# Kernel tuning notes

Measured on AMD Instinct MI355X. Metric: run time of the kernel, lower is better.

## Reference

```python
"""Hybrid streaming-encoder block: one DeepNorm post-LN layer with two parallel, gated token mixers.

Inputs:
  x          (BATCH, SEQ, D_MODEL) float32   frame features
  positions  (BATCH, SEQ) int32             absolute frame index (rotary phase of mixer B)
  weights    trunk-entry LayerNorm, per-layer stacked (leading DEPTH axis) parameters
Output:
  (BATCH, SEQ, D_MODEL) float32

Layer: h <- LN(alpha*h + W_out(sig(g_A)*P_A(A(h)*silu(z_A)) + sig(g_B)*P_B(B(h)*silu(z_B))))
  A: chunked attention, each frame sees its own chunk + 8 previous chunks, learned clipped
     relative-position bias per head (streaming Conformer / U2).
  B: multi-head latent attention (low-rank q and kv, decoupled shared rotary key), chunk-causal.
"""
import jax, jax.numpy as jnp
from jax import lax

D_MODEL = 1024
BATCH = 4
SEQ = 8192
DEPTH = 1

CHUNK = 64

A_HEADS = 8
A_HEAD_DIM = 64
A_WIDTH = A_HEADS * A_HEAD_DIM
A_LEFT_CHUNKS = 8
A_BAND = (A_LEFT_CHUNKS + 1) * CHUNK
REL_CLIP = 128

B_HEADS = 8
B_NOPE_DIM = 64
B_ROPE_DIM = 32
B_QK_DIM = B_NOPE_DIM + B_ROPE_DIM
B_V_DIM = 64
B_WIDTH = B_HEADS * B_V_DIM
Q_LORA = 256
KV_LORA = 128
ROPE_THETA = 10000.0
Q_BLOCK = 128

DEEPNORM_ALPHA = (2 * DEPTH) ** 0.25
DEEPNORM_BETA = (8 * DEPTH) ** -0.25
LN_EPS = 1e-5
RMS_EPS = 1e-6
NEG_INF = -1e30

IN_SPLITS = (A_WIDTH, A_WIDTH, A_WIDTH, A_WIDTH,
             Q_LORA, KV_LORA, B_ROPE_DIM, B_WIDTH,
             D_MODEL, D_MODEL)
IN_COLS = sum(IN_SPLITS)


def _split_points():
    pts, acc = [], 0
    for w in IN_SPLITS[:-1]:
        acc += w
        pts.append(acc)
    return pts


def layer_norm(x, g, b):
    xf = x.astype(jnp.float32)
    mu = jnp.mean(xf, axis=-1, keepdims=True)
    var = jnp.mean(jnp.square(xf - mu), axis=-1, keepdims=True)
    return ((xf - mu) * lax.rsqrt(var + LN_EPS) * g.astype(jnp.float32) + b.astype(jnp.float32)).astype(x.dtype)


def rms_norm(x, g):
    xf = x.astype(jnp.float32)
    return (xf * lax.rsqrt(jnp.mean(jnp.square(xf), axis=-1, keepdims=True) + RMS_EPS) * g.astype(jnp.float32)).astype(x.dtype)


def rope(x, positions):
    half = x.shape[-1] // 2
    inv_freq = ROPE_THETA ** (-jnp.arange(half, dtype=jnp.float32) / half)
    ang = positions.astype(jnp.float32)[..., None] * inv_freq
    cos = jnp.cos(ang)[:, :, None, :]
    sin = jnp.sin(ang)[:, :, None, :]
    x1 = x[..., :half].astype(jnp.float32)
    x2 = x[..., half:].astype(jnp.float32)
    return jnp.concatenate([x1 * cos - x2 * sin, x2 * cos + x1 * sin], axis=-1).astype(x.dtype)


def chunked_relpos_attention(q, k, v, rel_bias):
    B, S, H, Dh = q.shape
    n_chunks = S // CHUNK
    pad = A_LEFT_CHUNKS * CHUNK
    k_pad = jnp.pad(k, ((0, 0), (pad, 0), (0, 0), (0, 0)))
    v_pad = jnp.pad(v, ((0, 0), (pad, 0), (0, 0), (0, 0)))
    rel = jnp.clip(jnp.arange(CHUNK)[:, None] + pad - jnp.arange(A_BAND)[None, :], -REL_CLIP, REL_CLIP) + REL_CLIP
    bias = jnp.transpose(rel_bias[rel], (2, 0, 1)).astype(jnp.float32)
    scale = Dh ** -0.5

    def one_chunk(c):
        start = c * CHUNK
        qc = lax.dynamic_slice_in_dim(q, start, CHUNK, axis=1)
        kc = lax.dynamic_slice_in_dim(k_pad, start, A_BAND, axis=1)
        vc = lax.dynamic_slice_in_dim(v_pad, start, A_BAND, axis=1)
        s = jnp.einsum('bqhd,bkhd->bhqk', qc, kc).astype(jnp.float32) * scale + bias
        valid = (start - pad + jnp.arange(A_BAND)) >= 0
        s = jnp.where(valid[None, None, None, :], s, NEG_INF)
        p = jax.nn.softmax(s, axis=-1).astype(vc.dtype)
        return jnp.einsum('bhqk,bkhd->bqhd', p, vc)

    out = lax.map(one_chunk, jnp.arange(n_chunks))
    return jnp.transpose(out, (1, 0, 2, 3, 4)).reshape(B, S, H, Dh)


def chunk_causal_attention(q, k, v):
    B, S, H, Dqk = q.shape
    n_blocks = S // Q_BLOCK
    scale = Dqk ** -0.5
    key_chunk = jnp.arange(S) // CHUNK

    def one_block(i):
        start = i * Q_BLOCK
        qb = lax.dynamic_slice_in_dim(q, start, Q_BLOCK, axis=1)
        s = jnp.einsum('bqhd,bkhd->bhqk', qb, k).astype(jnp.float32) * scale
        q_chunk = (start + jnp.arange(Q_BLOCK)) // CHUNK
        mask = key_chunk[None, :] <= q_chunk[:, None]
        s = jnp.where(mask[None, None], s, NEG_INF)
        p = jax.nn.softmax(s, axis=-1).astype(v.dtype)
        return jnp.einsum('bhqk,bkhd->bqhd', p, v)

    out = lax.map(one_block, jnp.arange(n_blocks))
    return jnp.transpose(out, (1, 0, 2, 3, 4)).reshape(B, S, H, v.shape[-1])


def setup_inputs(seed: int = 0) -> dict:
    key = jax.random.key(seed)
    ks = jax.random.split(key, 16)
    f32 = jnp.float32
    nrm = lambda k, shape, s: jax.random.normal(k, shape, f32) * s
    return {
        "x": jax.random.normal(ks[0], (BATCH, SEQ, D_MODEL), f32),
        "positions": jnp.broadcast_to(jnp.arange(SEQ, dtype=jnp.int32), (BATCH, SEQ)),
        "ln_in_g": 1.0 + nrm(ks[1], (D_MODEL,), 0.01),
        "ln_in_b": nrm(ks[2], (D_MODEL,), 0.01),
        "w_in": nrm(ks[3], (DEPTH, D_MODEL, IN_COLS), D_MODEL ** -0.5),
        "b_in": nrm(ks[4], (DEPTH, IN_COLS), 0.01),
        "q_norm_g": 1.0 + nrm(ks[5], (DEPTH, Q_LORA), 0.01),
        "kv_norm_g": 1.0 + nrm(ks[6], (DEPTH, KV_LORA), 0.01),
        "w_uq": nrm(ks[7], (DEPTH, Q_LORA, B_HEADS * B_QK_DIM), Q_LORA ** -0.5),
        "w_ukv": nrm(ks[8], (DEPTH, KV_LORA, B_HEADS * (B_NOPE_DIM + B_V_DIM)), KV_LORA ** -0.5),
        "rel_bias": nrm(ks[9], (DEPTH, 2 * REL_CLIP + 1, A_HEADS), 0.2),
        "w_proj_a": nrm(ks[10], (DEPTH, A_WIDTH, D_MODEL), A_WIDTH ** -0.5 * DEEPNORM_BETA),
        "w_proj_b": nrm(ks[11], (DEPTH, B_WIDTH, D_MODEL), B_WIDTH ** -0.5 * DEEPNORM_BETA),
        "w_out": nrm(ks[12], (DEPTH, D_MODEL, D_MODEL), D_MODEL ** -0.5 * DEEPNORM_BETA),
        "ln_post_g": 1.0 + nrm(ks[13], (DEPTH, D_MODEL), 0.01),
        "ln_post_b": nrm(ks[14], (DEPTH, D_MODEL), 0.01),
    }


def reference(x, positions, ln_in_g, ln_in_b, w_in, b_in, q_norm_g, kv_norm_g, w_uq, w_ukv,
              rel_bias, w_proj_a, w_proj_b, w_out, ln_post_g, ln_post_b):
    B, S, _ = x.shape
    h = layer_norm(x, ln_in_g, ln_in_b)
    pts = _split_points()
    for l in range(DEPTH):
        proj = h @ w_in[l] + b_in[l]
        a_q, a_k, a_v, a_z, b_cq, b_ckv, b_kr, b_z, g_a, g_b = jnp.split(proj, pts, axis=-1)

        ya = chunked_relpos_attention(a_q.reshape(B, S, A_HEADS, A_HEAD_DIM),
                                      a_k.reshape(B, S, A_HEADS, A_HEAD_DIM),
                                      a_v.reshape(B, S, A_HEADS, A_HEAD_DIM), rel_bias[l])
        ya = (ya.reshape(B, S, A_WIDTH) * jax.nn.silu(a_z)) @ w_proj_a[l]

        cq = rms_norm(b_cq, q_norm_g[l])
        qb = (cq @ w_uq[l]).reshape(B, S, B_HEADS, B_QK_DIM)
        q_full = jnp.concatenate([qb[..., :B_NOPE_DIM], rope(qb[..., B_NOPE_DIM:], positions)], axis=-1)
        ckv = rms_norm(b_ckv, kv_norm_g[l])
        kv = (ckv @ w_ukv[l]).reshape(B, S, B_HEADS, B_NOPE_DIM + B_V_DIM)
        k_pe = rope(b_kr[:, :, None, :], positions)
        k_full = jnp.concatenate([kv[..., :B_NOPE_DIM],
                                  jnp.broadcast_to(k_pe, (B, S, B_HEADS, B_ROPE_DIM))], axis=-1)
        yb = chunk_causal_attention(q_full, k_full, kv[..., B_NOPE_DIM:])
        yb = (yb.reshape(B, S, B_WIDTH) * jax.nn.silu(b_z)) @ w_proj_b[l]

        mixed = jax.nn.sigmoid(g_a) * ya + jax.nn.sigmoid(g_b) * yb
        out = mixed @ w_out[l]
        h = layer_norm(DEEPNORM_ALPHA * h + out, ln_post_g[l], ln_post_b[l])
    return h
```

## Files before the change

### kernel.hip

```cpp
#include <hip/hip_runtime.h>
#include <hip/hip_cooperative_groups.h>
#include <cstdio>
#include <cstdint>
namespace cg = cooperative_groups;

#ifndef ONE_LAUNCH
#define ONE_LAUNCH 1
#endif

#define LAS __attribute__((address_space(3)))
typedef unsigned short bf16_t;
typedef short bf16x8 __attribute__((ext_vector_type(8)));
typedef short s16x4 __attribute__((ext_vector_type(4)));
typedef float f32x2 __attribute__((ext_vector_type(2)));
typedef float f32x4 __attribute__((ext_vector_type(4)));
typedef float f32x16 __attribute__((ext_vector_type(16)));
typedef unsigned u32x2 __attribute__((ext_vector_type(2)));
typedef unsigned u32x4 __attribute__((ext_vector_type(4)));

constexpr int NTOK = 32768, DMOD = 1024, SEQ = 8192;
constexpr int INC = 5024, INCP = 5120;
constexpr int C_AQ = 0, C_AK = 512, C_AV = 1024, C_AZ = 1536, C_CQ = 2048, C_CKV = 2304, C_KR = 2432, C_BZ = 2560, C_GA = 3072, C_GB = 4096;
constexpr float LOG2E = 1.4426950408889634f;
constexpr float C2A = 0.125f * LOG2E;
constexpr float C2B = 0.10206207261596575f * LOG2E;
constexpr float ALPHA = 1.189207115002721f;
constexpr float LN_EPS = 1e-5f, RMS_EPS = 1e-6f;

constexpr size_t MiB = 1u << 20;
constexpr size_t WS_BIAS = 1 * MiB;
constexpr size_t WS_STAT = 2 * MiB;
constexpr size_t WS_RS = 2 * MiB + 512 * 1024;
constexpr size_t WS_WUQ = 3 * MiB;
constexpr size_t WS_WUKV = 3 * MiB + 512 * 1024;
constexpr size_t WS_WP = 4 * MiB;
constexpr size_t WS_WOUT = 6 * MiB;
constexpr size_t WS_CS = 8 * MiB;
constexpr size_t WS_WIN = 12 * MiB;
constexpr size_t WS_KPE = 22 * MiB;
constexpr size_t WS_HB = 24 * MiB;
constexpr size_t WS_QB = 24 * MiB;
constexpr size_t WS_KB = 88 * MiB;
constexpr size_t WS_VB = 120 * MiB;
constexpr size_t WS_MIX = 88 * MiB;
constexpr size_t WS_PROJ = 152 * MiB;
constexpr size_t WS_PART = 24 * MiB;
constexpr size_t WS_END = 472 * MiB;

__device__ __forceinline__ unsigned cvt_pk_bf16(float lo, float hi) { unsigned r; asm volatile("v_cvt_pk_bf16_f32 %0, %1, %2" : "=v"(r) : "v"(lo), "v"(hi)); return r; }
__device__ __forceinline__ float bf_lo(unsigned w) { return __uint_as_float(w << 16); }
__device__ __forceinline__ float bf_hi(unsigned w) { return __uint_as_float(w & 0xffff0000u); }
__device__ __forceinline__ float bf1(bf16_t b) { return __uint_as_float(((unsigned)b) << 16); }
__device__ __forceinline__ float wave_sum(float v) {
#pragma unroll
    for (int o = 1; o < 64; o <<= 1) v += __shfl_xor(v, o);
    return v;
}
__device__ __forceinline__ float sigmoidf_(float x) { return __builtin_amdgcn_rcpf(1.0f + __builtin_amdgcn_exp2f(-x * LOG2E)); }
#define LDS_WAIT() asm volatile("s_waitcnt lgkmcnt(0)" ::: "memory")

namespace pg8 {
constexpr int BM = 256, BK = 64, HALF = 128, HTB = HALF * BK * 2, STAGE_BYTES = 8 * HTB, NXCD = 8, WGM = 8;
__host__ __device__ __forceinline__ int lds_byte(int r, int c) { const int st = (r >> 4) * 2 + (c >> 5), rr = r & 15, cc = c & 31, ob = rr * 64 + cc * 2; return st * 1024 + (ob ^ (((ob >> 9) & 1) << 5)); }
__host__ __device__ __forceinline__ void stage_rc(int b, int& R, int& C) { const int st = b / 1024, sb = b % 1024, swz = sb ^ (((sb >> 9) & 1) << 5); R = (st >> 1) * 16 + swz / 64; C = (st & 1) * 32 + (swz % 64) / 2; }
__host__ __device__ __forceinline__ int perm32(int rho) { const int n = rho >> 4, i = rho & 15; return 8 * (i >> 2) + 4 * n + (i & 3); }

struct Unit { int pm, pn; };
struct Gemm { const bf16_t* A; const bf16_t* Bt; int M, N, K, lda, ldb; };

struct StaticOrder {
    int nM, nN, nwg, G, c;
    __device__ void init(int M, int N, int G_, int c_) { nM = M / BM; nN = N / BM; nwg = nM * nN; G = G_; c = c_; }
    __device__ bool next(int i, Unit& u) const {
        const long L = (long)i * G + c; if (L >= nwg) return false;
        int wgid = (int)L; { const int q = nwg / NXCD, r = nwg % NXCD, xcd = wgid % NXCD, off = wgid / NXCD; wgid = (xcd < r ? xcd * (q + 1) : r * (q + 1) + (xcd - r) * q) + off; }
        const int nig = WGM * nN, gid = wgid / nig, fm = gid * WGM, gsz = (nM - fm) < WGM ? (nM - fm) : WGM;
        u.pm = fm + ((wgid % nig) % gsz); u.pn = (wgid % nig) / gsz; return true;
    }
};

typedef f32x4 Acc[2][2][4][2];

struct EpiProj {
    static constexpr bool PERM = true; static constexpr int MID_T = -1;
    bf16_t* O; const float* bias;
    __device__ __forceinline__ void mid(Acc&, const Unit&, int, int, int, int) const {}
    __device__ __forceinline__ void operator()(const Acc& acc, const Unit& u, int wr, int wc, int fr, int fq) const {
        const int row0 = u.pm * BM + wr * 64 + fr; const int col0 = u.pn * BM + wc * 32 + 8 * fq;
        const float sc = (u.pn < 2) ? C2A : 1.0f;
        const int actm = (u.pn >= 12) ? 2 : ((u.pn == 6 || u.pn == 7 || u.pn == 10 || u.pn == 11) ? 1 : 0);
        f32x4 bv[2][2];
#pragma unroll
        for (int bj = 0; bj < 2; ++bj)
#pragma unroll
            for (int n = 0; n < 2; ++n) bv[bj][n] = *(const f32x4*)(bias + col0 + bj * HALF + 4 * n);
#pragma unroll
        for (int ai = 0; ai < 2; ++ai)
#pragma unroll
            for (int m = 0; m < 4; ++m) { bf16_t* rowp = O + (size_t)(row0 + ai * HALF + m * 16) * INCP + col0;
#pragma unroll
                for (int bj = 0; bj < 2; ++bj) { f32x4 v0 = (acc[ai][bj][m][0] + bv[bj][0]) * sc, v1 = (acc[ai][bj][m][1] + bv[bj][1]) * sc;
                    if (actm) {
#pragma unroll
                        for (int j = 0; j < 4; ++j) { const float s0 = sigmoidf_(v0[j]), s1 = sigmoidf_(v1[j]); v0[j] = (actm == 2) ? s0 : v0[j] * s0; v1[j] = (actm == 2) ? s1 : v1[j] * s1; } }
                    u32x4 w; w.x = cvt_pk_bf16(v0[0], v0[1]); w.y = cvt_pk_bf16(v0[2], v0[3]); w.z = cvt_pk_bf16(v1[0], v1[1]); w.w = cvt_pk_bf16(v1[2], v1[3]);
                    *(u32x4*)(rowp + bj * HALF) = w; } }
    }
};
struct EpiKV {
    static constexpr bool PERM = true; static constexpr int MID_T = -1;
    bf16_t* KBp; bf16_t* VBp; const float* rs;
    __device__ __forceinline__ void mid(Acc&, const Unit&, int, int, int, int) const {}
    __device__ __forceinline__ void operator()(const Acc& acc, const Unit& u, int wr, int wc, int fr, int fq) const {
        const int row0 = u.pm * BM + wr * 64 + fr; int colt = u.pn * BM; bf16_t* base = KBp; if (colt >= 512) { base = VBp; colt -= 512; }
        const int col0 = colt + wc * 32 + 8 * fq;
#pragma unroll
        for (int ai = 0; ai < 2; ++ai)
#pragma unroll
            for (int m = 0; m < 4; ++m) { const int row = row0 + ai * HALF + m * 16; bf16_t* rowp = base + (size_t)row * 512 + col0;
#pragma unroll
                for (int bj = 0; bj < 2; ++bj) { const f32x4 v0 = acc[ai][bj][m][0], v1 = acc[ai][bj][m][1];
                    u32x4 w; w.x = cvt_pk_bf16(v0[0], v0[1]); w.y = cvt_pk_bf16(v0[2], v0[3]); w.z = cvt_pk_bf16(v1[0], v1[1]); w.w = cvt_pk_bf16(v1[2], v1[3]);
                    *(u32x4*)(rowp + bj * HALF) = w; } }
    }
};
struct EpiQ {
    static constexpr bool PERM = false; static constexpr int MID_T = -1;
    bf16_t* QBp; const float* rs; const float* cs;
    __device__ __forceinline__ void mid(Acc&, const Unit&, int, int, int, int) const {}
    __device__ __forceinline__ void operator()(const Acc& acc, const Unit& u, int wr, int wc, int fr, int fq) const {
        const int row0 = u.pm * BM + wr * 64 + fr;
#pragma unroll
        for (int bj = 0; bj < 2; ++bj) { const int cb = u.pn * BM + bj * HALF + wc * 32; const bool rope = ((cb >> 5) % 3) == 2;
#pragma unroll
            for (int ai = 0; ai < 2; ++ai)
#pragma unroll
                for (int m = 0; m < 4; ++m) { const int row = row0 + ai * HALF + m * 16;
                    f32x4 x1 = acc[ai][bj][m][0] * C2B, x2 = acc[ai][bj][m][1] * C2B;
                    if (rope) { const f32x4 cv = *(const f32x4*)(cs + (size_t)row * 32 + 4 * fq), sv = *(const f32x4*)(cs + (size_t)row * 32 + 16 + 4 * fq);
                        const f32x4 o1 = x1 * cv - x2 * sv, o2 = x2 * cv + x1 * sv; x1 = o1; x2 = o2; }
                    u32x2 w1, w2; w1.x = cvt_pk_bf16(x1[0], x1[1]); w1.y = cvt_pk_bf16(x1[2], x1[3]); w2.x = cvt_pk_bf16(x2[0], x2[1]); w2.y = cvt_pk_bf16(x2[2], x2[3]);
                    bf16_t* p = QBp + (size_t)row * 768 + cb + 4 * fq;
                    *(u32x2*)p = w1; *(u32x2*)(p + 16) = w2;
                    asm volatile("" ::: "memory"); } }
    }
};
template <int SECOND> struct EpiMix {
    static constexpr bool PERM = true; static constexpr int MID_T = -1;
    bf16_t* MIXp; const bf16_t* PROJp;
    __device__ __forceinline__ void mid(Acc&, const Unit&, int, int, int, int) const {}
    __device__ __forceinline__ void operator()(const Acc& acc, const Unit& u, int wr, int wc, int fr, int fq) const {
        const int row0 = u.pm * BM + wr * 64 + fr; const int col0 = u.pn * BM + wc * 32 + 8 * fq;
#pragma unroll
        for (int ai = 0; ai < 2; ++ai)
#pragma unroll
            for (int m = 0; m < 4; ++m) { const size_t row = (size_t)(row0 + ai * HALF + m * 16); const bf16_t* rowp = PROJp + row * INCP + col0 + (SECOND ? C_GB : C_GA);
#pragma unroll
                for (int bj = 0; bj < 2; ++bj) { const u32x4 gt = *(const u32x4*)(rowp + bj * HALF); u32x4 pv = (u32x4){0u, 0u, 0u, 0u};
                    if (SECOND) pv = *(const u32x4*)(MIXp + row * DMOD + col0 + bj * HALF);
                    float o[8];
#pragma unroll
                    for (int j = 0; j < 4; ++j) { o[2 * j] = bf_lo(pv[j]) + acc[ai][bj][m][j >> 1][(j & 1) * 2] * bf_lo(gt[j]); o[2 * j + 1] = bf_hi(pv[j]) + acc[ai][bj][m][j >> 1][(j & 1) * 2 + 1] * bf_hi(gt[j]); }
                    u32x4 w; w.x = cvt_pk_bf16(o[0], o[1]); w.y = cvt_pk_bf16(o[2], o[3]); w.z = cvt_pk_bf16(o[4], o[5]); w.w = cvt_pk_bf16(o[6], o[7]);
                    *(u32x4*)(MIXp + row * DMOD + col0 + bj * HALF) = w; }
                asm volatile("" ::: "memory"); }
    }
};
struct EpiOut {
    static constexpr bool PERM = false; static constexpr int MID_T = -1;
    float* Y; const float* X; const float* stat; const float* g; const float* b; float* part;
    __device__ __forceinline__ void mid(Acc&, const Unit&, int, int, int, int) const {}
    __device__ __forceinline__ void operator()(const Acc& acc, const Unit& u, int wr, int wc, int fr, int fq) const {
        const int row0 = u.pm * BM + wr * 64 + fr; const int col0 = u.pn * BM + wc * 32 + 4 * fq;
        f32x4 gv[2][2], bv[2][2];
#pragma unroll
        for (int bj = 0; bj < 2; ++bj)
#pragma unroll
            for (int n = 0; n < 2; ++n) { gv[bj][n] = *(const f32x4*)(g + col0 + bj * HALF + n * 16) * ALPHA; bv[bj][n] = *(const f32x4*)(b + col0 + bj * HALF + n * 16) * ALPHA; }
#pragma unroll
        for (int ai = 0; ai < 2; ++ai)
#pragma unroll
            for (int m = 0; m < 4; ++m) { const size_t row = (size_t)(row0 + ai * HALF + m * 16); const f32x2 st = *(const f32x2*)(stat + 2 * row); const size_t off = row * DMOD + col0;
                float s1 = 0.f, s2 = 0.f;
#pragma unroll
                for (int bj = 0; bj < 2; ++bj)
#pragma unroll
                    for (int n = 0; n < 2; ++n) { const f32x4 xv = *(const f32x4*)(X + off + bj * HALF + n * 16);
                        const f32x4 o = ((xv - st.x) * st.y) * gv[bj][n] + bv[bj][n] + acc[ai][bj][m][n];
                        s1 += (o[0] + o[1]) + (o[2] + o[3]); s2 += (o[0] * o[0] + o[1] * o[1]) + (o[2] * o[2] + o[3] * o[3]);
                        *(f32x4*)(Y + off + bj * HALF + n * 16) = o; }
                s1 += __shfl_xor(s1, 16); s1 += __shfl_xor(s1, 32); s2 += __shfl_xor(s2, 16); s2 += __shfl_xor(s2, 32);
                if (fq == 0) *(f32x2*)(part + row * 32 + (u.pn * 4 + wc) * 2) = (f32x2){s1, s2};
                asm volatile("" ::: "memory"); }
    }
};

template <class Epi, bool ALIGN_EPI = true, bool SP2 = true>
__device__ __forceinline__ void gemm_phase(LAS unsigned char* lds, const Gemm g, const StaticOrder& S, const Epi& E) {
    const int tid = threadIdx.x, wid = __builtin_amdgcn_readfirstlane(tid >> 6), lane = tid & 63, wr = wid >> 2, wc = wid & 3, fr = lane & 15, fq = lane >> 4;
    const int K = g.K, nt = K / BK;
    unsigned voffA[2], voffB[2];
#pragma unroll
    for (int i = 0; i < 2; ++i) { int R, C; stage_rc(tid * 16 + i * 8192, R, C); const int Rb = Epi::PERM ? ((R & ~31) + perm32(R & 31)) : R;
        voffA[i] = (unsigned)(R * g.lda + C) * 2u; voffB[i] = (unsigned)(Rb * g.ldb + C) * 2u; }
    const size_t kstep = (size_t)(BK * 2);
    const size_t hsA = (size_t)HALF * g.lda * 2, hsB = (size_t)HALF * g.ldb * 2;
    const size_t tsA = 2 * hsA, tsB = 2 * hsB;
    const unsigned ldsw = (unsigned)wid * 1024u;
    const int aoff = lds_byte(wr * 64 + fr, fq * 8), boff = lds_byte(wc * 32 + fr, fq * 8);
#define PG8_SA(b, h) (((b) * 2 + (h)) * HTB)
#define PG8_SB(b, h) ((4 + (b) * 2 + (h)) * HTB)
#define PG8_STAGE(bufoff, gbase, voff) do { _Pragma("unroll") for (int _i = 0; _i < 2; ++_i) \
        __builtin_amdgcn_global_load_lds((const unsigned*)((const char*)(gbase) + (voff)[_i]), (LAS unsigned*)(lds + (bufoff) + ldsw + _i * 8192), 16, 0, 0); } while (0)
#define PG8_LDA(dst, b, h) do { _Pragma("unroll") for (int m = 0; m < 4; ++m) _Pragma("unroll") for (int k = 0; k < 2; ++k) dst[m][k] = *(const LAS bf16x8*)(lds + PG8_SA(b, h) + aoff + m * 2048 + k * 1024); } while (0)
#define PG8_LDB(dst, b, h) do { _Pragma("unroll") for (int n = 0; n < 2; ++n) _Pragma("unroll") for (int k = 0; k < 2; ++k) dst[n][k] = *(const LAS bf16x8*)(lds + PG8_SB(b, h) + boff + n * 2048 + k * 1024); } while (0)
#define PG8_MMA(ai, bj, At, Bt) do { __builtin_amdgcn_s_setprio(1); _Pragma("unroll") for (int m = 0; m < 4; ++m) _Pragma("unroll") for (int n = 0; n < 2; ++n) _Pragma("unroll") for (int k = 0; k < 2; ++k) \
        acc[ai][bj][m][n] = __builtin_amdgcn_mfma_f32_16x16x32_bf16(Bt[n][k], At[m][k], acc[ai][bj][m][n], 0, 0, 0); __builtin_amdgcn_s_setprio(0); } while (0)
#define PG8_WAIT_V(n) asm volatile("s_waitcnt vmcnt(" #n ")" ::: "memory")
#define PG8_WAIT_L(n) asm volatile("s_waitcnt lgkmcnt(" #n ")" ::: "memory")
#define PG8_BAR __builtin_amdgcn_s_barrier()
#define PG8_SCHED __builtin_amdgcn_sched_barrier(0)
    Unit cur, nxt; int ui = 0;
    if (!S.next(0, cur)) return;
    Acc acc;
#pragma unroll
    for (int a = 0; a < 2; ++a)
#pragma unroll
        for (int b = 0; b < 2; ++b)
#pragma unroll
            for (int m = 0; m < 4; ++m)
#pragma unroll
                for (int n = 0; n < 2; ++n) acc[a][b][m][n] = (f32x4){0.f, 0.f, 0.f, 0.f};
    bf16x8 At[4][2], B0[2][2], B1[2][2];
    const char* cA = (const char*)g.A + (size_t)cur.pm * tsA; const char* cB = (const char*)g.Bt + (size_t)cur.pn * tsB;
    if constexpr (SP2) {
        PG8_STAGE(PG8_SB(0, 0), cB, voffB); PG8_STAGE(PG8_SB(0, 1), cB + hsB, voffB); PG8_STAGE(PG8_SA(0, 0), cA, voffA); PG8_STAGE(PG8_SA(0, 1), cA + hsA, voffA);
        if (wr == 1) PG8_BAR;
        PG8_WAIT_V(2); PG8_BAR;
        PG8_STAGE(PG8_SB(1, 0), cB + kstep, voffB); PG8_STAGE(PG8_SA(1, 0), cA + kstep, voffA); PG8_STAGE(PG8_SB(1, 1), cB + hsB + kstep, voffB);
        PG8_WAIT_V(6); PG8_BAR;
    }
    for (;;) {
        const bool has_next = S.next(ui + 1, nxt);
        const char* nA = has_next ? (const char*)g.A + (size_t)nxt.pm * tsA : cA; const char* nB = has_next ? (const char*)g.Bt + (size_t)nxt.pn * tsB : cB;
#pragma unroll 1
        for (int t = 0; t < nt; t += 2) {
            const bool last = (t == nt - 2);
            const char* a1 = cA + (size_t)(t + 1) * kstep;
            const char* a2 = last ? nA : cA + (size_t)(t + 2) * kstep; const char* b2 = last ? nB : cB + (size_t)(t + 2) * kstep;
            const char* a3 = a2 + kstep; const char* b3 = b2 + kstep;
            if constexpr (Epi::MID_T >= 0) { if (t == Epi::MID_T) E.mid(acc, cur, wr, wc, fr, fq); }
            PG8_LDB(B0, 0, 0); PG8_LDB(B1, 0, 1); PG8_SCHED; PG8_LDA(At, 0, 0); PG8_STAGE(PG8_SA(1, 1), a1 + hsA, voffA);
            PG8_WAIT_V(8); PG8_WAIT_L(0); PG8_BAR; PG8_MMA(0, 0, At, B0); PG8_MMA(0, 1, At, B1); PG8_BAR; PG8_SCHED;
            PG8_LDA(At, 0, 1); PG8_STAGE(PG8_SB(0, 0), b2, voffB); PG8_STAGE(PG8_SB(0, 1), b2 + hsB, voffB); PG8_STAGE(PG8_SA(0, 0), a2, voffA);
            PG8_WAIT_V(8); PG8_WAIT_L(0); PG8_BAR; PG8_MMA(1, 0, At, B0); PG8_MMA(1, 1, At, B1); PG8_BAR; PG8_SCHED;
            PG8_LDB(B0, 1, 0); PG8_LDB(B1, 1, 1); PG8_SCHED; PG8_LDA(At, 1, 0); PG8_STAGE(PG8_SA(0, 1), a2 + hsA, voffA);
            PG8_WAIT_V(8); PG8_WAIT_L(0); PG8_BAR; PG8_MMA(0, 0, At, B0); PG8_MMA(0, 1, At, B1); PG8_BAR; PG8_SCHED;
            PG8_LDA(At, 1, 1); PG8_STAGE(PG8_SB(1, 0), b3, voffB); PG8_STAGE(PG8_SB(1, 1), b3 + hsB, voffB); PG8_STAGE(PG8_SA(1, 0), a3, voffA);
            PG8_WAIT_V(8); PG8_WAIT_L(0); PG8_BAR; PG8_MMA(1, 0, At, B0); PG8_MMA(1, 1, At, B1); PG8_BAR; PG8_SCHED;
        }
        if constexpr (ALIGN_EPI) { if (wr == 0) PG8_BAR; }
        E(acc, cur, wr, wc, fr, fq);
        if (!has_next) break;
#pragma unroll
        for (int a = 0; a < 2; ++a)
#pragma unroll
            for (int b = 0; b < 2; ++b)
#pragma unroll
                for (int m = 0; m < 4; ++m)
#pragma unroll
                    for (int n = 0; n < 2; ++n) acc[a][b][m][n] = (f32x4){0.f, 0.f, 0.f, 0.f};
        cur = nxt; cA = nA; cB = nB; ++ui;
        if constexpr (ALIGN_EPI) { if (wr == 1) PG8_BAR; }
    }
    PG8_WAIT_V(0);
    if constexpr (!ALIGN_EPI) { if (wr == 0) PG8_BAR; }
    PG8_BAR;
#undef PG8_SA
#undef PG8_SB
#undef PG8_STAGE
#undef PG8_LDA
#undef PG8_LDB
#undef PG8_MMA
#undef PG8_WAIT_V
#undef PG8_WAIT_L
#undef PG8_BAR
#undef PG8_SCHED
}
}

namespace att {
constexpr int KOFF = 0, KSLOT = 12288, VOFF = 24576, VSLOT = 8192, WSF = 40960, OST = 43008, TAB = 75776, LDS_END = 77824;
constexpr float THR = 8.0f;
__device__ __forceinline__ int crow(int r, int hi) { return (r & 3) + 8 * (r >> 2) + 4 * hi; }
typedef short v4i16_t __attribute__((ext_vector_type(4)));
__device__ __forceinline__ s16x4 vtr(const LAS char* p) { return __builtin_bit_cast(s16x4, __builtin_amdgcn_ds_read_tr16_b64_v4i16((LAS v4i16_t*)p)); }

struct Ptrs { const bf16_t* PROJ; const bf16_t* QB; const bf16_t* KB; const bf16_t* VB; const bf16_t* KPE; bf16_t* YAB; const float* relb; };

__device__ __forceinline__ float max3_(float a, float b, float c) { return fmaxf(fmaxf(a, b), c); }
__device__ __forceinline__ float xhalf_max(float v) { auto rr = __builtin_amdgcn_permlane32_swap(__float_as_uint(v), __float_as_uint(v), false, false); return fmaxf(__uint_as_float(rr[0]), __uint_as_float(rr[1])); }
__device__ __forceinline__ float xhalf_sum(float v) { auto rr = __builtin_amdgcn_permlane32_swap(__float_as_uint(v), __float_as_uint(v), false, false); return __uint_as_float(rr[0]) + __uint_as_float(rr[1]); }

template <int MODE, bool DO_Q, bool DO_S>
__device__ __forceinline__ void att_step(const LAS char* kb, const LAS char* vp, const bf16x8 (&qr)[MODE ? 6 : 4], f32x16& pc0, f32x16& pc1, f32x16& pn0, f32x16& pn1, f32x16& o0, f32x16& o1,
                                         float& l_run, float nm, int dt, int ql, int hi, const LAS float* tab) {
    constexpr int ND0 = MODE ? 6 : 4;
    if (DO_Q) {
        if (MODE == 0) {
            if (dt >= 3) { const float bc = nm + tab[256];
#pragma unroll
                for (int r = 0; r < 16; ++r) { pn0[r] = bc; pn1[r] = bc; } }
            else {
#pragma unroll
                for (int r = 0; r < 16; ++r) { const int d0_ = 64 * dt + ql - crow(r, hi); const int i0 = (d0_ < 128 ? d0_ : 128) + 128; const int d1_ = d0_ - 32; const int i1 = (d1_ < 128 ? d1_ : 128) + 128;
                    pn0[r] = nm + tab[i0]; pn1[r] = nm + tab[i1]; } }
        } else {
#pragma unroll
            for (int r = 0; r < 16; ++r) { pn0[r] = nm; pn1[r] = nm; } }
#pragma unroll
        for (int d0 = 0; d0 < ND0; ++d0) {
            const bf16x8 a0 = *(const LAS bf16x8*)(kb + d0 * 2048), a1 = *(const LAS bf16x8*)(kb + d0 * 2048 + 512);
            pn0 = __builtin_amdgcn_mfma_f32_32x32x16_bf16(a0, qr[d0], pn0, 0, 0, 0);
            pn1 = __builtin_amdgcn_mfma_f32_32x32x16_bf16(a1, qr[d0], pn1, 0, 0, 0);
        }
    }
    if (DO_S) {
        float s0 = 0.f;
#pragma unroll
        for (int r = 0; r < 16; ++r) { pc0[r] = __builtin_amdgcn_exp2f(pc0[r]); pc1[r] = __builtin_amdgcn_exp2f(pc1[r]); s0 += pc0[r]; s0 += pc1[r]; }
        l_run += s0;
        u32x4 pw[4];
#pragma unroll
        for (int j = 0; j < 4; ++j) { pw[0][j] = cvt_pk_bf16(pc0[2 * j], pc0[2 * j + 1]); pw[1][j] = cvt_pk_bf16(pc0[8 + 2 * j], pc0[9 + 2 * j]);
            pw[2][j] = cvt_pk_bf16(pc1[2 * j], pc1[2 * j + 1]); pw[3][j] = cvt_pk_bf16(pc1[8 + 2 * j], pc1[9 + 2 * j]); }
#pragma unroll
        for (int ks = 0; ks < 4; ++ks) {
            const s16x4 l0 = vtr(vp + ks * 1024), h0 = vtr(vp + ks * 1024 + 512), l1 = vtr(vp + 4096 + ks * 1024), h1 = vtr(vp + 4096 + ks * 1024 + 512);
            const bf16x8 b0 = (bf16x8){l0[0], l0[1], l0[2], l0[3], h0[0], h0[1], h0[2], h0[3]}, b1 = (bf16x8){l1[0], l1[1], l1[2], l1[3], h1[0], h1[1], h1[2], h1[3]};
            const bf16x8 pa = __builtin_bit_cast(bf16x8, pw[ks]);
            o0 = __builtin_amdgcn_mfma_f32_32x32x16_bf16(pa, b0, o0, 0, 0, 0);
            o1 = __builtin_amdgcn_mfma_f32_32x32x16_bf16(pa, b1, o1, 0, 0, 0);
        }
    }
}

template <int MODE>
__device__ __forceinline__ void attn_unit(LAS char* lds, int b, int h, int qb, const Ptrs& P) {
    constexpr int ND0 = MODE ? 6 : 4;
    const int tid = threadIdx.x, lane = tid & 63, r32 = lane & 31, hi = lane >> 5; const int wid = __builtin_amdgcn_readfirstlane(tid >> 6);
    const size_t rowbase = (size_t)b * SEQ; const int q0 = qb * 256;
    const size_t qrow = rowbase + q0 + wid * 32 + r32;
    const bf16_t* Qp = MODE ? (P.QB + qrow * 768 + h * 96) : (P.PROJ + qrow * INCP + C_AQ + h * 64);
    bf16x8 qr[ND0];
#pragma unroll
    for (int d0 = 0; d0 < ND0; ++d0) qr[d0] = *(const bf16x8*)(Qp + d0 * 16 + hi * 8);
    const int cw = 4 * qb + (wid >> 1);
    const int t_first = MODE ? 0 : ((4 * qb - 8) > 0 ? (4 * qb - 8) : 0), t_last = 4 * qb + 3;
    const int w_lo = MODE ? 0 : (cw - 8);
    const int skey = tid >> 3, sc = tid & 7;
    const size_t ldk = MODE ? 512 : INCP;
    const bf16_t* ksrc = MODE ? (P.KB + (rowbase + skey) * 512 + h * 64 + sc * 8) : (P.PROJ + (rowbase + skey) * INCP + C_AK + h * 64 + sc * 8);
    const bf16_t* vsrc = MODE ? (P.VB + (rowbase + skey) * 512 + h * 64 + sc * 8) : (P.PROJ + (rowbase + skey) * INCP + C_AV + h * 64 + sc * 8);
    const bf16_t* psrc = P.KPE + (rowbase + (tid >> 2)) * 32 + (tid & 3) * 8;
    const int kdst = sc * 1024 + skey * 16, vdst = (sc >> 2) * 4096 + skey * 64 + (sc & 3) * 16, pdst = (8 + (tid & 3)) * 1024 + (tid >> 2) * 16;
    LAS float* wsf = (LAS float*)(lds + WSF + wid * 256);
    LAS float* tab = (LAS float*)(lds + TAB);
    if (MODE == 0) { if (tid < 257) tab[tid] = P.relb[tid * 8 + h] * LOG2E; }
    u32x4 rk, rv, rp;
#define ATT_LOADK(t) do { rk = *(const u32x4*)(ksrc + (size_t)(t) * 64 * ldk); if (MODE == 1) { if (tid < 256) rp = *(const u32x4*)(psrc + (size_t)(t) * 64 * 32); } } while (0)
#define ATT_LOADV(t) do { rv = *(const u32x4*)(vsrc + (size_t)(t) * 64 * ldk); } while (0)
#define ATT_STOREK(buf) do { *(LAS u32x4*)(lds + KOFF + (buf) * KSLOT + kdst) = rk; if (MODE == 1) { if (tid < 256) *(LAS u32x4*)(lds + KOFF + (buf) * KSLOT + pdst) = rp; } } while (0)
#define ATT_STOREV(buf) do { *(LAS u32x4*)(lds + VOFF + (buf) * VSLOT + vdst) = rv; } while (0)
    ATT_LOADK(t_first); ATT_STOREK(t_first & 1);
    __syncthreads();
    float m_run = 0.f, l_run = 0.f; bool first = true;
    f32x16 o0, o1, pc0, pc1, pn0, pn1;
#pragma unroll
    for (int r = 0; r < 16; ++r) { o0[r] = 0.f; o1[r] = 0.f; pc0[r] = 0.f; pc1[r] = 0.f; pn0[r] = 0.f; pn1[r] = 0.f; }
    const int ql = (wid & 1) * 32 + r32;
    const LAS char* kb0 = lds + KOFF + hi * 1024 + r32 * 16;
    const LAS char* vp0 = lds + VOFF + ((lane >> 4) & 1) * 32 + (lane & 3) * 8 + (4 * hi + ((lane & 15) >> 2)) * 64;
#pragma unroll 2
    for (int t = t_first - 1; t <= t_last; ++t) {
        const bool ldk2 = (t + 2 <= t_last), ldv1 = (t + 1 <= t_last);
        if (ldk2) ATT_LOADK(t + 2);
        if (ldv1) ATT_LOADV(t + 1);
        const bool actS = (t >= t_first) && (t >= w_lo) && (t <= cw);
        const bool actQ = (t + 1 >= w_lo) && (t + 1 <= cw);
        if (actS) {
            float rm = max3_(pc0[0], pc1[0], pc0[1]);
#pragma unroll
            for (int r = 1; r < 15; r += 2) rm = max3_(rm, pc1[r], pc0[r + 1]);
#pragma unroll
            for (int r = 2; r < 16; r += 2) rm = max3_(rm, pc1[r], pc0[r + 1 < 16 ? r + 1 : r]);
            rm = fmaxf(rm, pc1[15]);
            rm = xhalf_max(rm);
            if (first || __any(rm > THR)) {
                const float dl = first ? rm : fmaxf(rm, 0.f); m_run += dl;
#pragma unroll
                for (int r = 0; r < 16; ++r) { pc0[r] -= dl; pc1[r] -= dl; }
                if (!first) {
                    const float f = __builtin_amdgcn_exp2f(-dl); l_run *= f;
                    if (hi == 0) wsf[r32] = f;
                    LDS_WAIT();
#pragma unroll
                    for (int r = 0; r < 16; ++r) { const float fr_ = wsf[crow(r, hi)]; o0[r] *= fr_; o1[r] *= fr_; }
                }
                first = false;
            }
        }
        const LAS char* kb = kb0 + ((t + 1) & 1) * KSLOT; const LAS char* vp = vp0 + (t & 1) * VSLOT;
        const float nm = -m_run; const int dt = cw - (t + 1);
        if (actS && actQ) att_step<MODE, true, true>(kb, vp, qr, pc0, pc1, pn0, pn1, o0, o1, l_run, nm, dt, ql, hi, tab);
        else if (actS) att_step<MODE, false, true>(kb, vp, qr, pc0, pc1, pn0, pn1, o0, o1, l_run, nm, dt, ql, hi, tab);
        else if (actQ) att_step<MODE, true, false>(kb, vp, qr, pc0, pc1, pn0, pn1, o0, o1, l_run, nm, dt, ql, hi, tab);
        pc0 = pn0; pc1 = pn1;
        if (ldk2) ATT_STOREK(t & 1);
        if (ldv1) ATT_STOREV((t + 1) & 1);
        __syncthreads();
    }
#undef ATT_LOADK
#undef ATT_LOADV
#undef ATT_STOREK
#undef ATT_STOREV
    const float lt = xhalf_sum(l_run);
    if (hi == 0) wsf[32 + r32] = lt;
    LDS_WAIT();
    LAS bf16_t* stg = (LAS bf16_t*)(lds + OST + wid * 4096);
#pragma unroll
    for (int r = 0; r < 16; ++r) { const int orow = crow(r, hi); const float rl = __builtin_amdgcn_rcpf(wsf[32 + orow]);
        stg[orow * 64 + r32] = (bf16_t)(cvt_pk_bf16(o0[r] * rl, 0.f) & 0xffffu); stg[orow * 64 + 32 + r32] = (bf16_t)(cvt_pk_bf16(o1[r] * rl, 0.f) & 0xffffu); }
    LDS_WAIT();
    const int zc = MODE ? C_BZ : C_AZ;
#pragma unroll
    for (int i = 0; i < 4; ++i) { const int row = i * 8 + (lane >> 3), ch = lane & 7; const u32x4 v = *(const LAS u32x4*)(stg + row * 64 + ch * 8);
        const size_t grow = rowbase + q0 + wid * 32 + row;
        const u32x4 z = *(const u32x4*)(P.PROJ + grow * INCP + zc + h * 64 + ch * 8); u32x4 w;
#pragma unroll
        for (int j = 0; j < 4; ++j) w[j] = cvt_pk_bf16(bf_lo(v[j]) * bf_lo(z[j]), bf_hi(v[j]) * bf_hi(z[j]));
        *(u32x4*)(P.YAB + grow * DMOD + (MODE ? 512 : 0) + h * 64 + ch * 8) = w; }
    __syncthreads();
}
}

template <int MAP>
__device__ __forceinline__ void tr_item(const float* W, int N, bf16_t* WT, int ldt, int coff, const float* gain, LAS float* scr, int item, int lane) {
    const int nblk = N / 32, kb = item / nblk, nb = item % nblk, k0 = 64 * kb, n0 = 32 * nb;
#pragma unroll 8
    for (int i = 0; i < 32; ++i) { const int kk = 2 * i + (lane >> 5); float v = W[(size_t)(k0 + kk) * N + n0 + (lane & 31)]; if (gain) v *= gain[k0 + kk]; scr[kk * 33 + (lane & 31)] = v; }
    LDS_WAIT();
    const int c = lane & 7;
#pragma unroll
    for (int j = 0; j < 4; ++j) { const int n = (lane >> 3) + 8 * j; const LAS float* s = scr + (8 * c) * 33 + n;
        u32x4 o; o.x = cvt_pk_bf16(s[0 * 33], s[1 * 33]); o.y = cvt_pk_bf16(s[2 * 33], s[3 * 33]); o.z = cvt_pk_bf16(s[4 * 33], s[5 * 33]); o.w = cvt_pk_bf16(s[6 * 33], s[7 * 33]);
        const int nn = n0 + n; const int orow = (MAP == 1) ? ((((nn & 127) < 64) ? 0 : 512) + (nn >> 7) * 64 + (nn & 63)) : ((MAP == 2) ? (nn < 2464 ? nn : nn + 96) : nn);
        *(u32x4*)(WT + (size_t)orow * ldt + coff + k0 + 8 * c) = o; }
    LDS_WAIT();
}

__device__ __forceinline__ void grid_bar(unsigned* cnt, unsigned target) {
    asm volatile("s_waitcnt vmcnt(0)" ::: "memory");
    __syncthreads();
    if (threadIdx.x == 0) {
        __builtin_amdgcn_fence(__ATOMIC_RELEASE, "agent");
        asm volatile("s_waitcnt vmcnt(0)" ::: "memory");
        __hip_atomic_fetch_add(cnt, 1u, __ATOMIC_RELAXED, __HIP_MEMORY_SCOPE_AGENT);
        while (__hip_atomic_load(cnt, __ATOMIC_RELAXED, __HIP_MEMORY_SCOPE_AGENT) < target) __builtin_amdgcn_s_sleep(2);
        __builtin_amdgcn_fence(__ATOMIC_ACQUIRE, "agent");
        asm volatile("s_waitcnt vmcnt(0)" ::: "memory");
    }
    __syncthreads();
}

struct Args { const void* in[16]; float* out; unsigned char* ws; int lo, hi, sel, pad; };
constexpr int NPH = 8;
constexpr int LDS_BYTES = 135168;

__global__ void __launch_bounds__(512, 2) fwd(Args a) {
    extern __shared__ __attribute__((aligned(16))) unsigned char lds_raw[];
    LAS unsigned char* lds = (LAS unsigned char*)lds_raw;
    const int G = gridDim.x, bx = blockIdx.x;
    const int vcu = (G % 8 == 0) ? (bx % 8) * (G / 8) + bx / 8 : bx;
    const int NGW = G * 8, NGT = G * 512;
#define PH_IDS int tid = threadIdx.x; asm volatile("" : "+v"(tid)); const int lane = tid & 63, wave = __builtin_amdgcn_readfirstlane(tid >> 6); const int gw = vcu * 8 + wave, gt = bx * 512 + tid; (void)lane; (void)gw; (void)gt;
    unsigned char* ws = a.ws;
    const float* x = (const float*)a.in[0]; const int* pos = (const int*)a.in[1];
    const float* ln_in_g = (const float*)a.in[2]; const float* ln_in_b = (const float*)a.in[3];
    const float* w_in = (const float*)a.in[4]; const float* b_in = (const float*)a.in[5];
    const float* q_norm_g = (const float*)a.in[6]; const float* kv_norm_g = (const float*)a.in[7];
    const float* w_uq = (const float*)a.in[8]; const float* w_ukv = (const float*)a.in[9];
    const float* rel_bias = (const float*)a.in[10];
    const float* w_proj_a = (const float*)a.in[11]; const float* w_proj_b = (const float*)a.in[12]; const float* w_out = (const float*)a.in[13];
    const float* ln_post_g = (const float*)a.in[14]; const float* ln_post_b = (const float*)a.in[15];
    float* BIAS = (float*)(ws + WS_BIAS); float* STAT = (float*)(ws + WS_STAT); float* RS = (float*)(ws + WS_RS); float* CS = (float*)(ws + WS_CS); float* PART = (float*)(ws + WS_PART);
    bf16_t* WUQ = (bf16_t*)(ws + WS_WUQ); bf16_t* WUKV = (bf16_t*)(ws + WS_WUKV); bf16_t* WP = (bf16_t*)(ws + WS_WP); bf16_t* WOUT = (bf16_t*)(ws + WS_WOUT); bf16_t* WIN = (bf16_t*)(ws + WS_WIN);
    bf16_t* KPE = (bf16_t*)(ws + WS_KPE); bf16_t* HB = (bf16_t*)(ws + WS_HB); bf16_t* QB = (bf16_t*)(ws + WS_QB); bf16_t* KB = (bf16_t*)(ws + WS_KB); bf16_t* VB = (bf16_t*)(ws + WS_VB);
    bf16_t* MIX = (bf16_t*)(ws + WS_MIX); bf16_t* PROJ = (bf16_t*)(ws + WS_PROJ); bf16_t* YAB = (bf16_t*)a.out;
    cg::grid_group grid = cg::this_grid();
    const int lo = a.lo, hi = a.hi;
#ifndef PHMASK
#define PHMASK 0xff
#endif
#define IN(k) (((PHMASK >> (k)) & 1) && lo <= (k) && (k) < hi)
    unsigned* barw = (unsigned*)ws;
#define SEAM(k) do { if (IN(k) && IN((k) + 1)) { if ((k) == 0) grid.sync(); else grid_bar(barw, (unsigned)(k) * (unsigned)G); } } while (0)

    if (IN(0)) {
        PH_IDS
        LAS float* scr = (LAS float*)(lds + wave * 16384);
        constexpr int I_IN = 16 * 157, I_UQ = 4 * 24, I_UKV = 2 * 32, I_PA = 8 * 32, I_PB = 8 * 32, I_OUT = 16 * 32;
        constexpr int NITEMS = I_IN + I_UQ + I_UKV + I_PA + I_PB + I_OUT;
        for (int it = gw; it < NITEMS; it += NGW) {
            int r = it;
            if (r < I_IN) { tr_item<2>(w_in, INC, WIN, 1024, 0, nullptr, scr, r, lane); continue; } r -= I_IN;
            if (r < I_UQ) { tr_item<0>(w_uq, 768, WUQ, 256, 0, q_norm_g, scr, r, lane); continue; } r -= I_UQ;
            if (r < I_UKV) { tr_item<1>(w_ukv, 1024, WUKV, 256, 0, kv_norm_g, scr, r, lane); continue; } r -= I_UKV;
            if (r < I_PA) { tr_item<0>(w_proj_a, 1024, WP, 1024, 0, nullptr, scr, r, lane); continue; } r -= I_PA;
            if (r < I_PB) { tr_item<0>(w_proj_b, 1024, WP, 1024, 512, nullptr, scr, r, lane); continue; } r -= I_PB;
            tr_item<0>(w_out, 1024, WOUT, 1024, 0, nullptr, scr, r, lane);
        }
        for (int i = gt; i < 12288; i += NGT) *(u32x4*)(WIN + (size_t)2464 * 1024 + (size_t)i * 8) = (u32x4){0u, 0u, 0u, 0u};
        for (int i = gt; i < 16384; i += NGT) *(u32x4*)(WUKV + (size_t)(i >> 4) * 256 + 128 + (i & 15) * 8) = (u32x4){0u, 0u, 0u, 0u};
        for (int i = gt; i < INCP; i += NGT) BIAS[i] = (i < 2464) ? b_in[i] : ((i < 2560) ? 0.f : b_in[i - 96]);
        for (int i = gt; i < NTOK * 16; i += NGT) { const int t = i >> 4, k = i & 15; const float inv = exp2f(-(float)k * 0.83048202372184058f); const float ang = (float)pos[t] * inv;
            CS[(size_t)t * 32 + k] = cosf(ang); CS[(size_t)t * 32 + 16 + k] = sinf(ang); }
        for (int m = gw; m < NTOK; m += NGW) {
            const f32x4* xr = (const f32x4*)(x + (size_t)m * DMOD) + lane; f32x4 v[4]; float s = 0.f;
#pragma unroll
            for (int j = 0; j < 4; ++j) { v[j] = xr[64 * j]; s += (v[j].x + v[j].y) + (v[j].z + v[j].w); }
            const float mean = wave_sum(s) * (1.f / DMOD); float s2 = 0.f;
#pragma unroll
            for (int j = 0; j < 4; ++j) { v[j] = v[j] - mean; s2 += (v[j].x * v[j].x + v[j].y * v[j].y) + (v[j].z * v[j].z + v[j].w * v[j].w); }
            const float rstd = 1.f / sqrtf(wave_sum(s2) * (1.f / DMOD) + LN_EPS);
            if (lane == 0) { STAT[2 * m] = mean; STAT[2 * m + 1] = rstd; }
            u32x2* o8 = (u32x2*)(HB + (size_t)m * DMOD) + lane;
#pragma unroll
            for (int j = 0; j < 4; ++j) { const f32x4 gv = ((const f32x4*)ln_in_g)[lane + 64 * j], bv = ((const f32x4*)ln_in_b)[lane + 64 * j]; const f32x4 hv = v[j] * rstd * gv + bv;
                u32x2 w; w.x = cvt_pk_bf16(hv.x, hv.y); w.y = cvt_pk_bf16(hv.z, hv.w); o8[64 * j] = w; }
        }
        __syncthreads();
    }
    SEAM(0);
    if (IN(1)) {
        pg8::Gemm g{HB, WIN, NTOK, INCP, 1024, 1024, 1024}; pg8::StaticOrder S; S.init(NTOK, INCP, G, bx);
        pg8::EpiProj E{PROJ, BIAS};
        pg8::gemm_phase<pg8::EpiProj>(lds, g, S, E);
    }
    SEAM(1);
    if (IN(2)) {
        PH_IDS
        const int sub = lane >> 4, l16 = lane & 15;
        for (int m0 = gw * 4; m0 < NTOK; m0 += NGW * 4) {
            const int m = m0 + sub; bf16_t* pr = PROJ + (size_t)m * INCP;
            const u32x4 q0 = *((const u32x4*)(pr + C_CQ) + l16), q1 = *((const u32x4*)(pr + C_CQ) + 16 + l16);
            const u32x4 kk = *((const u32x4*)(pr + C_CKV) + l16);
            float x1 = 0.f, x2 = 0.f, cc = 0.f, ss = 0.f;
            { x1 = bf1(pr[C_KR + l16]); x2 = bf1(pr[C_KR + 16 + l16]); cc = CS[(size_t)m * 32 + l16]; ss = CS[(size_t)m * 32 + 16 + l16]; }
            float sq = 0.f, sk = 0.f;
#pragma unroll
            for (int j = 0; j < 4; ++j) { const float a0 = bf_lo(q0[j]), a1 = bf_hi(q0[j]), a2 = bf_lo(q1[j]), a3 = bf_hi(q1[j]), k0 = bf_lo(kk[j]), k1 = bf_hi(kk[j]);
                sq += (a0 * a0 + a1 * a1) + (a2 * a2 + a3 * a3); sk += k0 * k0 + k1 * k1; }
#pragma unroll
            for (int o = 1; o < 16; o <<= 1) { sq += __shfl_xor(sq, o); sk += __shfl_xor(sk, o); }
            const float rq = 1.f / sqrtf(sq * (1.f / 256.f) + RMS_EPS), rk_ = 1.f / sqrtf(sk * (1.f / 128.f) + RMS_EPS);
            u32x4 o0, o1, o2;
#pragma unroll
            for (int j = 0; j < 4; ++j) { o0[j] = cvt_pk_bf16(bf_lo(q0[j]) * rq, bf_hi(q0[j]) * rq); o1[j] = cvt_pk_bf16(bf_lo(q1[j]) * rq, bf_hi(q1[j]) * rq); o2[j] = cvt_pk_bf16(bf_lo(kk[j]) * rk_, bf_hi(kk[j]) * rk_); }
            *((u32x4*)(pr + C_CQ) + l16) = o0; *((u32x4*)(pr + C_CQ) + 16 + l16) = o1; *((u32x4*)(pr + C_CKV) + l16) = o2;
            KPE[(size_t)m * 32 + l16] = (bf16_t)(cvt_pk_bf16(x1 * cc - x2 * ss, 0.f) & 0xffffu); KPE[(size_t)m * 32 + 16 + l16] = (bf16_t)(cvt_pk_bf16(x2 * cc + x1 * ss, 0.f) & 0xffffu);
        }
    }
    SEAM(2);
    if (IN(3)) {
        { pg8::Gemm g{PROJ + C_CQ, WUQ, NTOK, 768, 256, INCP, 256}; pg8::StaticOrder S; S.init(NTOK, 768, G, bx);
          pg8::EpiQ E{QB, RS, CS}; pg8::gemm_phase<pg8::EpiQ>(lds, g, S, E); }
        { pg8::Gemm g{PROJ + C_CKV, WUKV, NTOK, 1024, 256, INCP, 256}; pg8::StaticOrder S; S.init(NTOK, 1024, G, G - 1 - bx);
          pg8::EpiKV E{KB, VB, RS}; pg8::gemm_phase<pg8::EpiKV>(lds, g, S, E); }
    }
    SEAM(3);
    if (IN(4)) {
        att::Ptrs P{PROJ, QB, KB, VB, KPE, YAB, rel_bias};
        if (a.sel & 1) for (int j = vcu; j < 1024; j += G) { const int r = j >> 8, v = j & 255, bh = v >> 3, s = v & 7; const int qb = (r == 0) ? s : (r == 1) ? 15 - s : (r == 2) ? 16 + s : 31 - s;
            att::attn_unit<1>((LAS char*)lds, bh >> 3, bh & 7, qb, P); }
        if (a.sel & 2) for (int j = vcu; j < 1024; j += G) { const int bh = j >> 5, qb = j & 31; att::attn_unit<0>((LAS char*)lds, bh >> 3, bh & 7, qb, P); }
    }
    SEAM(4);
    if (IN(5)) {
        pg8::StaticOrder S; S.init(NTOK, 1024, G, bx);
        { pg8::Gemm g{YAB, WP, NTOK, 1024, 512, 1024, 1024}; pg8::EpiMix<0> E{MIX, PROJ}; pg8::gemm_phase<pg8::EpiMix<0>>(lds, g, S, E); }
        { pg8::Gemm g{YAB + 512, WP + 512, NTOK, 1024, 512, 1024, 1024}; pg8::EpiMix<1> E{MIX, PROJ}; pg8::gemm_phase<pg8::EpiMix<1>>(lds, g, S, E); }
    }
    SEAM(5);
    if (IN(6)) {
        pg8::Gemm g{MIX, WOUT, NTOK, 1024, 1024, 1024, 1024}; pg8::StaticOrder S; S.init(NTOK, 1024, G, bx);
        pg8::EpiOut E{a.out, x, STAT, ln_in_g, ln_in_b, PART}; pg8::gemm_phase<pg8::EpiOut>(lds, g, S, E);
    }
    SEAM(6);
    if (IN(7)) {
        PH_IDS
        f32x4 gv[4], bv[4];
#pragma unroll
        for (int j = 0; j < 4; ++j) { gv[j] = ((const f32x4*)ln_post_g)[lane + 64 * j]; bv[j] = ((const f32x4*)ln_post_b)[lane + 64 * j]; }
        for (int m = gw * 2; m < NTOK; m += NGW * 2) {
            f32x4* xr0 = (f32x4*)(a.out + (size_t)m * DMOD) + lane; f32x4* xr1 = xr0 + 256; f32x4 v0[4], v1[4];
#pragma unroll
            for (int j = 0; j < 4; ++j) { v0[j] = xr0[64 * j]; v1[j] = xr1[64 * j]; }
            const float pp = (lane < 32) ? PART[(size_t)m * 32 + lane] : PART[(size_t)(m + 1) * 32 + (lane - 32)];
            float e = pp;
#pragma unroll
            for (int o = 2; o < 32; o <<= 1) e += __shfl_xor(e, o);
            const float sum0 = __shfl(e, 0), sq0 = __shfl(e, 1), sum1 = __shfl(e, 32), sq1 = __shfl(e, 33);
            const float mean0 = sum0 * (1.f / DMOD), mean1 = sum1 * (1.f / DMOD);
            const float rstd0 = 1.f / sqrtf(fmaxf(sq0 * (1.f / DMOD) - mean0 * mean0, 0.f) + LN_EPS), rstd1 = 1.f / sqrtf(fmaxf(sq1 * (1.f / DMOD) - mean1 * mean1, 0.f) + LN_EPS);
#pragma unroll
            for (int j = 0; j < 4; ++j) { xr0[64 * j] = (v0[j] - mean0) * rstd0 * gv[j] + bv[j]; xr1[64 * j] = (v1[j] - mean1) * rstd1 * gv[j] + bv[j]; }
        }
    }
#undef IN
#undef SEAM
}

extern "C" void kernel_launch(void* const* d_in, const int* in_sizes, int n_in, void* d_out, int out_size, void* d_ws, size_t ws_size, hipStream_t stream) {
    static int grid = 0;
    if (grid == 0) {
        if (n_in != 16 || out_size != NTOK * DMOD || ws_size < WS_END) { fprintf(stderr, "kernel_launch: unexpected shapes (n_in %d, out %d, ws %zu)\n", n_in, out_size, ws_size); grid = -1; return; }
        int dev = 0, cus = 0, per_cu = 0;
        hipGetDevice(&dev); hipDeviceGetAttribute(&cus, hipDeviceAttributeMultiprocessorCount, dev);
        hipFuncSetAttribute((const void*)fwd, hipFuncAttributeMaxDynamicSharedMemorySize, LDS_BYTES);
        hipOccupancyMaxActiveBlocksPerMultiprocessor(&per_cu, (const void*)fwd, 512, LDS_BYTES);
        (void)hipGetLastError();
        if (per_cu < 1) per_cu = 1;
        grid = cus;
        if (grid > cus * per_cu) grid = cus * per_cu;
    }
    if (grid < 0) return;
    hipMemsetAsync(d_ws, 0, 4096, stream);
    Args a{};
    for (int i = 0; i < 16; ++i) a.in[i] = d_in[i];
    a.out = (float*)d_out; a.ws = (unsigned char*)d_ws;
    a.sel = 3;
#if defined(PROBE_PHASE)
    { Args pa = a; pa.lo = PROBE_PHASE; pa.hi = PROBE_PHASE + 1; pa.sel = PROBE_SEL; hipLaunchKernelGGL(fwd, dim3(grid), dim3(512), LDS_BYTES, stream, pa); }
#endif
#if ONE_LAUNCH
    a.lo = 0; a.hi = NPH;
    void* args[] = {&a};
    hipError_t e = hipLaunchCooperativeKernel((const void*)fwd, dim3(grid), dim3(512), args, LDS_BYTES, stream);
    if (e != hipSuccess) fprintf(stderr, "cooperative launch failed: %s (grid %d)\n", hipGetErrorString(e), grid);
#else
    for (int p = 0; p < NPH; ++p) { a.lo = p; a.hi = p + 1; hipLaunchKernelGGL(fwd, dim3(grid), dim3(512), LDS_BYTES, stream, a); }
#endif
}
```

Baseline: 1.443 ms.

## Use FP8 scaled MFMA for input projection and restructure epilogue and attention loads

```diff
diff --git a/kernel.hip b/kernel.hip
--- a/kernel.hip
+++ b/kernel.hip
@@ -4,6 +4,9 @@
 #include <cstdint>
 namespace cg = cooperative_groups;
 
+#ifndef MIX_ONE
+#define MIX_ONE 0
+#endif
 #ifndef ONE_LAUNCH
 #define ONE_LAUNCH 1
 #endif
@@ -17,6 +20,8 @@
 typedef float f32x16 __attribute__((ext_vector_type(16)));
 typedef unsigned u32x2 __attribute__((ext_vector_type(2)));
 typedef unsigned u32x4 __attribute__((ext_vector_type(4)));
+typedef int i32x4 __attribute__((ext_vector_type(4)));
+typedef int i32x8 __attribute__((ext_vector_type(8)));
 
 constexpr int NTOK = 32768, DMOD = 1024, SEQ = 8192;
 constexpr int INC = 5024, INCP = 5120;
@@ -99,7 +104,7 @@
 #pragma unroll
             for (int m = 0; m < 4; ++m) { bf16_t* rowp = O + (size_t)(row0 + ai * HALF + m * 16) * INCP + col0;
 #pragma unroll
-                for (int bj = 0; bj < 2; ++bj) { f32x4 v0 = (acc[ai][bj][m][0] + bv[bj][0]) * sc, v1 = (acc[ai][bj][m][1] + bv[bj][1]) * sc;
+                for (int bj = 0; bj < 2; ++bj) { f32x4 v0 = (acc[ai][bj][m][0] * 0.03125f + bv[bj][0]) * sc, v1 = (acc[ai][bj][m][1] * 0.03125f + bv[bj][1]) * sc;
                     if (actm) {
 #pragma unroll
                         for (int j = 0; j < 4; ++j) { const float s0 = sigmoidf_(v0[j]), s1 = sigmoidf_(v1[j]); v0[j] = (actm == 2) ? s0 : v0[j] * s0; v1[j] = (actm == 2) ? s1 : v1[j] * s1; } }
@@ -133,16 +138,19 @@
 #pragma unroll
         for (int bj = 0; bj < 2; ++bj) { const int cb = u.pn * BM + bj * HALF + wc * 32; const bool rope = ((cb >> 5) % 3) == 2;
 #pragma unroll
-            for (int ai = 0; ai < 2; ++ai)
+            for (int ai = 0; ai < 2; ++ai) {
+                f32x4 cv[4], sv[4];
+                if (rope) {
+#pragma unroll
+                    for (int m = 0; m < 4; ++m) { const int row = row0 + ai * HALF + m * 16; cv[m] = *(const f32x4*)(cs + (size_t)row * 32 + 4 * fq); sv[m] = *(const f32x4*)(cs + (size_t)row * 32 + 16 + 4 * fq); } }
 #pragma unroll
                 for (int m = 0; m < 4; ++m) { const int row = row0 + ai * HALF + m * 16;
                     f32x4 x1 = acc[ai][bj][m][0] * C2B, x2 = acc[ai][bj][m][1] * C2B;
-                    if (rope) { const f32x4 cv = *(const f32x4*)(cs + (size_t)row * 32 + 4 * fq), sv = *(const f32x4*)(cs + (size_t)row * 32 + 16 + 4 * fq);
-                        const f32x4 o1 = x1 * cv - x2 * sv, o2 = x2 * cv + x1 * sv; x1 = o1; x2 = o2; }
+                    if (rope) { const f32x4 o1 = x1 * cv[m] - x2 * sv[m], o2 = x2 * cv[m] + x1 * sv[m]; x1 = o1; x2 = o2; }
                     u32x2 w1, w2; w1.x = cvt_pk_bf16(x1[0], x1[1]); w1.y = cvt_pk_bf16(x1[2], x1[3]); w2.x = cvt_pk_bf16(x2[0], x2[1]); w2.y = cvt_pk_bf16(x2[2], x2[3]);
                     bf16_t* p = QBp + (size_t)row * 768 + cb + 4 * fq;
-                    *(u32x2*)p = w1; *(u32x2*)(p + 16) = w2;
-                    asm volatile("" ::: "memory"); } }
+                    *(u32x2*)p = w1; *(u32x2*)(p + 16) = w2; }
+                asm volatile("" ::: "memory"); } }
     }
 };
 template <int SECOND> struct EpiMix {
@@ -152,15 +160,50 @@
     __device__ __forceinline__ void operator()(const Acc& acc, const Unit& u, int wr, int wc, int fr, int fq) const {
         const int row0 = u.pm * BM + wr * 64 + fr; const int col0 = u.pn * BM + wc * 32 + 8 * fq;
 #pragma unroll
+        for (int ai = 0; ai < 2; ++ai) {
+            u32x4 gt[4][2], pv[4][2];
+#pragma unroll
+            for (int m = 0; m < 4; ++m) { const size_t row = (size_t)(row0 + ai * HALF + m * 16); const bf16_t* rowp = PROJp + row * INCP + col0 + (SECOND ? C_GB : C_GA);
+#pragma unroll
+                for (int bj = 0; bj < 2; ++bj) { gt[m][bj] = *(const u32x4*)(rowp + bj * HALF); pv[m][bj] = (u32x4){0u, 0u, 0u, 0u};
+                    if (SECOND) pv[m][bj] = *(const u32x4*)(MIXp + row * DMOD + col0 + bj * HALF); } }
+#pragma unroll
+            for (int m = 0; m < 4; ++m) { const size_t row = (size_t)(row0 + ai * HALF + m * 16);
+#pragma unroll
+                for (int bj = 0; bj < 2; ++bj) { float o[8];
+#pragma unroll
+                    for (int j = 0; j < 4; ++j) { o[2 * j] = bf_lo(pv[m][bj][j]) + acc[ai][bj][m][j >> 1][(j & 1) * 2] * bf_lo(gt[m][bj][j]); o[2 * j + 1] = bf_hi(pv[m][bj][j]) + acc[ai][bj][m][j >> 1][(j & 1) * 2 + 1] * bf_hi(gt[m][bj][j]); }
+                    u32x4 w; w.x = cvt_pk_bf16(o[0], o[1]); w.y = cvt_pk_bf16(o[2], o[3]); w.z = cvt_pk_bf16(o[4], o[5]); w.w = cvt_pk_bf16(o[6], o[7]);
+                    *(u32x4*)(MIXp + row * DMOD + col0 + bj * HALF) = w; } }
+            asm volatile("" ::: "memory"); }
+    }
+};
+struct EpiMix1 {
+    static constexpr bool PERM = true; static constexpr int MID_T = 8;
+    bf16_t* MIXp; const bf16_t* PROJp;
+    __device__ __forceinline__ void mid(Acc& acc, const Unit& u, int wr, int wc, int fr, int fq) const {
+        const int row0 = u.pm * BM + wr * 64 + fr; const int col0 = u.pn * BM + wc * 32 + 8 * fq;
+#pragma unroll
         for (int ai = 0; ai < 2; ++ai)
 #pragma unroll
-            for (int m = 0; m < 4; ++m) { const size_t row = (size_t)(row0 + ai * HALF + m * 16); const bf16_t* rowp = PROJp + row * INCP + col0 + (SECOND ? C_GB : C_GA);
-#pragma unroll
-                for (int bj = 0; bj < 2; ++bj) { const u32x4 gt = *(const u32x4*)(rowp + bj * HALF); u32x4 pv = (u32x4){0u, 0u, 0u, 0u};
-                    if (SECOND) pv = *(const u32x4*)(MIXp + row * DMOD + col0 + bj * HALF);
-                    float o[8];
-#pragma unroll
-                    for (int j = 0; j < 4; ++j) { o[2 * j] = bf_lo(pv[j]) + acc[ai][bj][m][j >> 1][(j & 1) * 2] * bf_lo(gt[j]); o[2 * j + 1] = bf_hi(pv[j]) + acc[ai][bj][m][j >> 1][(j & 1) * 2 + 1] * bf_hi(gt[j]); }
+            for (int m = 0; m < 4; ++m) { const bf16_t* rowp = PROJp + (size_t)(row0 + ai * HALF + m * 16) * INCP + col0;
+#pragma unroll
+                for (int bj = 0; bj < 2; ++bj) { const u32x4 ga = *(const u32x4*)(rowp + C_GA + bj * HALF), gb = *(const u32x4*)(rowp + C_GB + bj * HALF);
+#pragma unroll
+                    for (int j = 0; j < 4; ++j) { const float r0 = bf_lo(ga[j]) * __builtin_amdgcn_rcpf(bf_lo(gb[j])), r1 = bf_hi(ga[j]) * __builtin_amdgcn_rcpf(bf_hi(gb[j]));
+                        acc[ai][bj][m][j >> 1][(j & 1) * 2] *= r0; acc[ai][bj][m][j >> 1][(j & 1) * 2 + 1] *= r1; } }
+                asm volatile("" ::: "memory"); }
+    }
+    __device__ __forceinline__ void operator()(const Acc& acc, const Unit& u, int wr, int wc, int fr, int fq) const {
+        const int row0 = u.pm * BM + wr * 64 + fr; const int col0 = u.pn * BM + wc * 32 + 8 * fq;
+#pragma unroll
+        for (int ai = 0; ai < 2; ++ai)
+#pragma unroll
+            for (int m = 0; m < 4; ++m) { const size_t row = (size_t)(row0 + ai * HALF + m * 16); const bf16_t* rowp = PROJp + row * INCP + col0 + C_GB;
+#pragma unroll
+                for (int bj = 0; bj < 2; ++bj) { const u32x4 gb = *(const u32x4*)(rowp + bj * HALF); float o[8];
+#pragma unroll
+                    for (int j = 0; j < 4; ++j) { o[2 * j] = acc[ai][bj][m][j >> 1][(j & 1) * 2] * bf_lo(gb[j]); o[2 * j + 1] = acc[ai][bj][m][j >> 1][(j & 1) * 2 + 1] * bf_hi(gb[j]); }
                     u32x4 w; w.x = cvt_pk_bf16(o[0], o[1]); w.y = cvt_pk_bf16(o[2], o[3]); w.z = cvt_pk_bf16(o[4], o[5]); w.w = cvt_pk_bf16(o[6], o[7]);
                     *(u32x4*)(MIXp + row * DMOD + col0 + bj * HALF) = w; }
                 asm volatile("" ::: "memory"); }
@@ -172,30 +215,34 @@
     __device__ __forceinline__ void mid(Acc&, const Unit&, int, int, int, int) const {}
     __device__ __forceinline__ void operator()(const Acc& acc, const Unit& u, int wr, int wc, int fr, int fq) const {
         const int row0 = u.pm * BM + wr * 64 + fr; const int col0 = u.pn * BM + wc * 32 + 4 * fq;
-        f32x4 gv[2][2], bv[2][2];
-#pragma unroll
-        for (int bj = 0; bj < 2; ++bj)
-#pragma unroll
-            for (int n = 0; n < 2; ++n) { gv[bj][n] = *(const f32x4*)(g + col0 + bj * HALF + n * 16) * ALPHA; bv[bj][n] = *(const f32x4*)(b + col0 + bj * HALF + n * 16) * ALPHA; }
 #pragma unroll
         for (int ai = 0; ai < 2; ++ai)
 #pragma unroll
-            for (int m = 0; m < 4; ++m) { const size_t row = (size_t)(row0 + ai * HALF + m * 16); const f32x2 st = *(const f32x2*)(stat + 2 * row); const size_t off = row * DMOD + col0;
-                float s1 = 0.f, s2 = 0.f;
-#pragma unroll
-                for (int bj = 0; bj < 2; ++bj)
-#pragma unroll
-                    for (int n = 0; n < 2; ++n) { const f32x4 xv = *(const f32x4*)(X + off + bj * HALF + n * 16);
-                        const f32x4 o = ((xv - st.x) * st.y) * gv[bj][n] + bv[bj][n] + acc[ai][bj][m][n];
-                        s1 += (o[0] + o[1]) + (o[2] + o[3]); s2 += (o[0] * o[0] + o[1] * o[1]) + (o[2] * o[2] + o[3] * o[3]);
-                        *(f32x4*)(Y + off + bj * HALF + n * 16) = o; }
-                s1 += __shfl_xor(s1, 16); s1 += __shfl_xor(s1, 32); s2 += __shfl_xor(s2, 16); s2 += __shfl_xor(s2, 32);
-                if (fq == 0) *(f32x2*)(part + row * 32 + (u.pn * 4 + wc) * 2) = (f32x2){s1, s2};
+            for (int mp = 0; mp < 2; ++mp) {
+                f32x4 xv[2][2][2]; f32x2 st[2];
+#pragma unroll
+                for (int mm = 0; mm < 2; ++mm) { const size_t row = (size_t)(row0 + ai * HALF + (2 * mp + mm) * 16); st[mm] = *(const f32x2*)(stat + 2 * row);
+#pragma unroll
+                    for (int bj = 0; bj < 2; ++bj)
+#pragma unroll
+                        for (int n = 0; n < 2; ++n) xv[mm][bj][n] = *(const f32x4*)(X + row * DMOD + col0 + bj * HALF + n * 16); }
+#pragma unroll
+                for (int mm = 0; mm < 2; ++mm) { const int m = 2 * mp + mm; const size_t row = (size_t)(row0 + ai * HALF + m * 16); const size_t off = row * DMOD + col0;
+                    float s1 = 0.f, s2 = 0.f;
+#pragma unroll
+                    for (int bj = 0; bj < 2; ++bj)
+#pragma unroll
+                        for (int n = 0; n < 2; ++n) { const f32x4 gv = *(const f32x4*)(g + col0 + bj * HALF + n * 16) * ALPHA, bv = *(const f32x4*)(b + col0 + bj * HALF + n * 16) * ALPHA;
+                            const f32x4 o = ((xv[mm][bj][n] - st[mm].x) * st[mm].y) * gv + bv + acc[ai][bj][m][n];
+                            s1 += (o[0] + o[1]) + (o[2] + o[3]); s2 += (o[0] * o[0] + o[1] * o[1]) + (o[2] * o[2] + o[3] * o[3]);
+                            *(f32x4*)(Y + off + bj * HALF + n * 16) = o; }
+                    s1 += __shfl_xor(s1, 16); s1 += __shfl_xor(s1, 32); s2 += __shfl_xor(s2, 16); s2 += __shfl_xor(s2, 32);
+                    if (fq == 0) *(f32x2*)(part + row * 32 + (u.pn * 4 + wc) * 2) = (f32x2){s1, s2}; }
                 asm volatile("" ::: "memory"); }
     }
 };
 
-template <class Epi, bool ALIGN_EPI = true, bool SP2 = true>
+template <class Epi, bool ALIGN_EPI = true, bool SP2 = true, bool FP8 = false>
 __device__ __forceinline__ void gemm_phase(LAS unsigned char* lds, const Gemm g, const StaticOrder& S, const Epi& E) {
     const int tid = threadIdx.x, wid = __builtin_amdgcn_readfirstlane(tid >> 6), lane = tid & 63, wr = wid >> 2, wc = wid & 3, fr = lane & 15, fq = lane >> 4;
     const int K = g.K, nt = K / BK;
@@ -214,14 +261,17 @@
         __builtin_amdgcn_global_load_lds((const unsigned*)((const char*)(gbase) + (voff)[_i]), (LAS unsigned*)(lds + (bufoff) + ldsw + _i * 8192), 16, 0, 0); } while (0)
 #define PG8_LDA(dst, b, h) do { _Pragma("unroll") for (int m = 0; m < 4; ++m) _Pragma("unroll") for (int k = 0; k < 2; ++k) dst[m][k] = *(const LAS bf16x8*)(lds + PG8_SA(b, h) + aoff + m * 2048 + k * 1024); } while (0)
 #define PG8_LDB(dst, b, h) do { _Pragma("unroll") for (int n = 0; n < 2; ++n) _Pragma("unroll") for (int k = 0; k < 2; ++k) dst[n][k] = *(const LAS bf16x8*)(lds + PG8_SB(b, h) + boff + n * 2048 + k * 1024); } while (0)
-#define PG8_MMA(ai, bj, At, Bt) do { __builtin_amdgcn_s_setprio(1); _Pragma("unroll") for (int m = 0; m < 4; ++m) _Pragma("unroll") for (int n = 0; n < 2; ++n) _Pragma("unroll") for (int k = 0; k < 2; ++k) \
-        acc[ai][bj][m][n] = __builtin_amdgcn_mfma_f32_16x16x32_bf16(Bt[n][k], At[m][k], acc[ai][bj][m][n], 0, 0, 0); __builtin_amdgcn_s_setprio(0); } while (0)
+#define PG8_CAT(x0, x1) __builtin_shufflevector(__builtin_bit_cast(i32x4, x0), __builtin_bit_cast(i32x4, x1), 0, 1, 2, 3, 4, 5, 6, 7)
+#define PG8_MMA(ai, bj, At, Bt) do { __builtin_amdgcn_s_setprio(1); _Pragma("unroll") for (int m = 0; m < 4; ++m) _Pragma("unroll") for (int n = 0; n < 2; ++n) { \
+        if constexpr (FP8) { asm volatile("v_mfma_scale_f32_16x16x128_f8f6f4 %0, %1, %2, %0, %3, %3 op_sel_hi:[0,0,0]" : "+v"(acc[ai][bj][m][n]) : "v"(PG8_CAT(Bt[n][0], Bt[n][1])), "v"(PG8_CAT(At[m][0], At[m][1])), "v"(one_scale)); } \
+        else { _Pragma("unroll") for (int k = 0; k < 2; ++k) acc[ai][bj][m][n] = __builtin_amdgcn_mfma_f32_16x16x32_bf16(Bt[n][k], At[m][k], acc[ai][bj][m][n], 0, 0, 0); } } __builtin_amdgcn_s_setprio(0); } while (0)
 #define PG8_WAIT_V(n) asm volatile("s_waitcnt vmcnt(" #n ")" ::: "memory")
 #define PG8_WAIT_L(n) asm volatile("s_waitcnt lgkmcnt(" #n ")" ::: "memory")
 #define PG8_BAR __builtin_amdgcn_s_barrier()
 #define PG8_SCHED __builtin_amdgcn_sched_barrier(0)
     Unit cur, nxt; int ui = 0;
     if (!S.next(0, cur)) return;
+    int one_scale = 0x7f7f7f7f; asm volatile("" : "+v"(one_scale));
     Acc acc;
 #pragma unroll
     for (int a = 0; a < 2; ++a)
@@ -260,6 +310,7 @@
             PG8_WAIT_V(8); PG8_WAIT_L(0); PG8_BAR; PG8_MMA(1, 0, At, B0); PG8_MMA(1, 1, At, B1); PG8_BAR; PG8_SCHED;
         }
         if constexpr (ALIGN_EPI) { if (wr == 0) PG8_BAR; }
+        if constexpr (FP8) asm volatile("s_nop 15\n\ts_nop 15" ::: "memory");
         E(acc, cur, wr, wc, fr, fq);
         if (!has_next) break;
 #pragma unroll
@@ -282,6 +333,7 @@
 #undef PG8_LDA
 #undef PG8_LDB
 #undef PG8_MMA
+#undef PG8_CAT
 #undef PG8_WAIT_V
 #undef PG8_WAIT_L
 #undef PG8_BAR
@@ -358,21 +410,18 @@
     const int cw = 4 * qb + (wid >> 1);
     const int t_first = MODE ? 0 : ((4 * qb - 8) > 0 ? (4 * qb - 8) : 0), t_last = 4 * qb + 3;
     const int w_lo = MODE ? 0 : (cw - 8);
-    const int skey = tid >> 3, sc = tid & 7;
     const size_t ldk = MODE ? 512 : INCP;
-    const bf16_t* ksrc = MODE ? (P.KB + (rowbase + skey) * 512 + h * 64 + sc * 8) : (P.PROJ + (rowbase + skey) * INCP + C_AK + h * 64 + sc * 8);
-    const bf16_t* vsrc = MODE ? (P.VB + (rowbase + skey) * 512 + h * 64 + sc * 8) : (P.PROJ + (rowbase + skey) * INCP + C_AV + h * 64 + sc * 8);
-    const bf16_t* psrc = P.KPE + (rowbase + (tid >> 2)) * 32 + (tid & 3) * 8;
-    const int kdst = sc * 1024 + skey * 16, vdst = (sc >> 2) * 4096 + skey * 64 + (sc & 3) * 16, pdst = (8 + (tid & 3)) * 1024 + (tid >> 2) * 16;
+    const int vkey = 16 * (wid & 3) + (lane >> 2);
+    const bf16_t* ksrc = (MODE ? (P.KB + (rowbase + lane) * 512 + h * 64) : (P.PROJ + (rowbase + lane) * INCP + C_AK + h * 64)) + wid * 8;
+    const bf16_t* vsrc = (MODE ? (P.VB + (rowbase + vkey) * 512 + h * 64) : (P.PROJ + (rowbase + vkey) * INCP + C_AV + h * 64)) + (wid >> 2) * 32 + (lane & 3) * 8;
+    const bf16_t* psrc = P.KPE + (rowbase + lane) * 32 + (wid & 3) * 8;
     LAS float* wsf = (LAS float*)(lds + WSF + wid * 256);
     LAS float* tab = (LAS float*)(lds + TAB);
     if (MODE == 0) { if (tid < 257) tab[tid] = P.relb[tid * 8 + h] * LOG2E; }
-    u32x4 rk, rv, rp;
-#define ATT_LOADK(t) do { rk = *(const u32x4*)(ksrc + (size_t)(t) * 64 * ldk); if (MODE == 1) { if (tid < 256) rp = *(const u32x4*)(psrc + (size_t)(t) * 64 * 32); } } while (0)
-#define ATT_LOADV(t) do { rv = *(const u32x4*)(vsrc + (size_t)(t) * 64 * ldk); } while (0)
-#define ATT_STOREK(buf) do { *(LAS u32x4*)(lds + KOFF + (buf) * KSLOT + kdst) = rk; if (MODE == 1) { if (tid < 256) *(LAS u32x4*)(lds + KOFF + (buf) * KSLOT + pdst) = rp; } } while (0)
-#define ATT_STOREV(buf) do { *(LAS u32x4*)(lds + VOFF + (buf) * VSLOT + vdst) = rv; } while (0)
-    ATT_LOADK(t_first); ATT_STOREK(t_first & 1);
+#define ATT_DMA(src, off) __builtin_amdgcn_global_load_lds((const unsigned*)(src), (LAS unsigned*)(lds + (off)), 16, 0, 0)
+#define ATT_LOADK(t, buf) do { ATT_DMA(ksrc + (size_t)(t) * 64 * ldk, KOFF + (buf) * KSLOT + wid * 1024); if (MODE == 1) { if (wid < 4) ATT_DMA(psrc + (size_t)(t) * 64 * 32, KOFF + (buf) * KSLOT + (8 + wid) * 1024); } } while (0)
+#define ATT_LOADV(t, buf) ATT_DMA(vsrc + (size_t)(t) * 64 * ldk, VOFF + (buf) * VSLOT + wid * 1024)
+    ATT_LOADK(t_first, t_first & 1);
     __syncthreads();
     float m_run = 0.f, l_run = 0.f; bool first = true;
     f32x16 o0, o1, pc0, pc1, pn0, pn1;
@@ -384,8 +433,8 @@
 #pragma unroll 2
     for (int t = t_first - 1; t <= t_last; ++t) {
         const bool ldk2 = (t + 2 <= t_last), ldv1 = (t + 1 <= t_last);
-        if (ldk2) ATT_LOADK(t + 2);
-        if (ldv1) ATT_LOADV(t + 1);
+        if (ldk2) ATT_LOADK(t + 2, t & 1);
+        if (ldv1) ATT_LOADV(t + 1, (t + 1) & 1);
         const bool actS = (t >= t_first) && (t >= w_lo) && (t <= cw);
         const bool actQ = (t + 1 >= w_lo) && (t + 1 <= cw);
         if (actS) {
@@ -416,14 +465,11 @@
         else if (actS) att_step<MODE, false, true>(kb, vp, qr, pc0, pc1, pn0, pn1, o0, o1, l_run, nm, dt, ql, hi, tab);
         else if (actQ) att_step<MODE, true, false>(kb, vp, qr, pc0, pc1, pn0, pn1, o0, o1, l_run, nm, dt, ql, hi, tab);
         pc0 = pn0; pc1 = pn1;
-        if (ldk2) ATT_STOREK(t & 1);
-        if (ldv1) ATT_STOREV((t + 1) & 1);
         __syncthreads();
     }
 #undef ATT_LOADK
 #undef ATT_LOADV
-#undef ATT_STOREK
-#undef ATT_STOREV
+#undef ATT_DMA
     const float lt = xhalf_sum(l_run);
     if (hi == 0) wsf[32 + r32] = lt;
     LDS_WAIT();
@@ -455,7 +501,12 @@
     for (int j = 0; j < 4; ++j) { const int n = (lane >> 3) + 8 * j; const LAS float* s = scr + (8 * c) * 33 + n;
         u32x4 o; o.x = cvt_pk_bf16(s[0 * 33], s[1 * 33]); o.y = cvt_pk_bf16(s[2 * 33], s[3 * 33]); o.z = cvt_pk_bf16(s[4 * 33], s[5 * 33]); o.w = cvt_pk_bf16(s[6 * 33], s[7 * 33]);
         const int nn = n0 + n; const int orow = (MAP == 1) ? ((((nn & 127) < 64) ? 0 : 512) + (nn >> 7) * 64 + (nn & 63)) : ((MAP == 2) ? (nn < 2464 ? nn : nn + 96) : nn);
-        *(u32x4*)(WT + (size_t)orow * ldt + coff + k0 + 8 * c) = o; }
+        if (MAP == 2) {
+            unsigned w0 = 0u, w1 = 0u;
+            w0 = __builtin_amdgcn_cvt_pk_fp8_f32(s[0 * 33] * 32.f, s[1 * 33] * 32.f, w0, false); w0 = __builtin_amdgcn_cvt_pk_fp8_f32(s[2 * 33] * 32.f, s[3 * 33] * 32.f, w0, true);
+            w1 = __builtin_amdgcn_cvt_pk_fp8_f32(s[4 * 33] * 32.f, s[5 * 33] * 32.f, w1, false); w1 = __builtin_amdgcn_cvt_pk_fp8_f32(s[6 * 33] * 32.f, s[7 * 33] * 32.f, w1, true);
+            *(u32x2*)((unsigned char*)WT + (size_t)orow * ldt + coff + k0 + 8 * c) = (u32x2){w0, w1};
+        } else *(u32x4*)(WT + (size_t)orow * ldt + coff + k0 + 8 * c) = o; }
     LDS_WAIT();
 }
 
@@ -520,7 +571,7 @@
             if (r < I_PB) { tr_item<0>(w_proj_b, 1024, WP, 1024, 512, nullptr, scr, r, lane); continue; } r -= I_PB;
             tr_item<0>(w_out, 1024, WOUT, 1024, 0, nullptr, scr, r, lane);
         }
-        for (int i = gt; i < 12288; i += NGT) *(u32x4*)(WIN + (size_t)2464 * 1024 + (size_t)i * 8) = (u32x4){0u, 0u, 0u, 0u};
+        for (int i = gt; i < 6144; i += NGT) *(u32x4*)((unsigned char*)WIN + (size_t)2464 * 1024 + (size_t)i * 16) = (u32x4){0u, 0u, 0u, 0u};
         for (int i = gt; i < 16384; i += NGT) *(u32x4*)(WUKV + (size_t)(i >> 4) * 256 + 128 + (i & 15) * 8) = (u32x4){0u, 0u, 0u, 0u};
         for (int i = gt; i < INCP; i += NGT) BIAS[i] = (i < 2464) ? b_in[i] : ((i < 2560) ? 0.f : b_in[i - 96]);
         for (int i = gt; i < NTOK * 16; i += NGT) { const int t = i >> 4, k = i & 15; const float inv = exp2f(-(float)k * 0.83048202372184058f); const float ang = (float)pos[t] * inv;
@@ -534,18 +585,18 @@
             for (int j = 0; j < 4; ++j) { v[j] = v[j] - mean; s2 += (v[j].x * v[j].x + v[j].y * v[j].y) + (v[j].z * v[j].z + v[j].w * v[j].w); }
             const float rstd = 1.f / sqrtf(wave_sum(s2) * (1.f / DMOD) + LN_EPS);
             if (lane == 0) { STAT[2 * m] = mean; STAT[2 * m + 1] = rstd; }
-            u32x2* o8 = (u32x2*)(HB + (size_t)m * DMOD) + lane;
+            unsigned* o4 = (unsigned*)((unsigned char*)HB + (size_t)m * DMOD) + lane;
 #pragma unroll
             for (int j = 0; j < 4; ++j) { const f32x4 gv = ((const f32x4*)ln_in_g)[lane + 64 * j], bv = ((const f32x4*)ln_in_b)[lane + 64 * j]; const f32x4 hv = v[j] * rstd * gv + bv;
-                u32x2 w; w.x = cvt_pk_bf16(hv.x, hv.y); w.y = cvt_pk_bf16(hv.z, hv.w); o8[64 * j] = w; }
+                unsigned w = 0u; w = __builtin_amdgcn_cvt_pk_fp8_f32(hv.x, hv.y, w, false); w = __builtin_amdgcn_cvt_pk_fp8_f32(hv.z, hv.w, w, true); o4[64 * j] = w; }
         }
         __syncthreads();
     }
     SEAM(0);
     if (IN(1)) {
-        pg8::Gemm g{HB, WIN, NTOK, INCP, 1024, 1024, 1024}; pg8::StaticOrder S; S.init(NTOK, INCP, G, bx);
+        pg8::Gemm g{HB, WIN, NTOK, INCP, 512, 512, 512}; pg8::StaticOrder S; S.init(NTOK, INCP, G, bx);
         pg8::EpiProj E{PROJ, BIAS};
-        pg8::gemm_phase<pg8::EpiProj>(lds, g, S, E);
+        pg8::gemm_phase<pg8::EpiProj, true, true, true>(lds, g, S, E);
     }
     SEAM(1);
     if (IN(2)) {
@@ -588,8 +639,12 @@
     SEAM(4);
     if (IN(5)) {
         pg8::StaticOrder S; S.init(NTOK, 1024, G, bx);
+#if MIX_ONE
+        { pg8::Gemm g{YAB, WP, NTOK, 1024, 1024, 1024, 1024}; pg8::EpiMix1 E{MIX, PROJ}; pg8::gemm_phase<pg8::EpiMix1>(lds, g, S, E); }
+#else
         { pg8::Gemm g{YAB, WP, NTOK, 1024, 512, 1024, 1024}; pg8::EpiMix<0> E{MIX, PROJ}; pg8::gemm_phase<pg8::EpiMix<0>>(lds, g, S, E); }
         { pg8::Gemm g{YAB + 512, WP + 512, NTOK, 1024, 512, 1024, 1024}; pg8::EpiMix<1> E{MIX, PROJ}; pg8::gemm_phase<pg8::EpiMix<1>>(lds, g, S, E); }
+#endif
     }
     SEAM(5);
     if (IN(6)) {
```

New measurement: 1.249 ms. 13.4% less time.
